# Kernel optimization log

Measured on AMD Instinct MI355X. Metric: run time of the kernel, lower is better.

Reference implementation:

```python
import math
import jax, jax.numpy as jnp
from jax import lax
import numpy as np

D_MODEL = 1024
BATCH = 8
SEQ = 2048
DEPTH = 1
DEC_BATCH = 128
DEC_SEQ = 1

D_MIX = D_MODEL
HG_WIDTH = D_MIX // 2
GDN_WIDTH = D_MIX - HG_WIDTH
HG_HEADS = 4
HG_KEY = 128
HG_VAL = HG_WIDTH // HG_HEADS
GDN_HEADS = 4
GDN_DK = 128
GDN_DV = GDN_WIDTH // GDN_HEADS
CONV_W = 4
CHUNK = 64
EPS = 1e-6

SPLITS = (HG_HEADS * HG_KEY, HG_HEADS * HG_KEY, HG_WIDTH, HG_WIDTH,
          GDN_HEADS * GDN_DK, GDN_HEADS * GDN_DK, GDN_WIDTH, GDN_WIDTH,
          GDN_HEADS, GDN_HEADS)
D_IN = sum(SPLITS)
SPLIT_POINTS = tuple(int(v) for v in np.cumsum(SPLITS)[:-1])
CONV_CH = 2 * GDN_HEADS * GDN_DK + GDN_WIDTH


def rmsnorm(x, w):
    x32 = x.astype(jnp.float32)
    y = x32 * lax.rsqrt(jnp.mean(x32 * x32, axis=-1, keepdims=True) + EPS)
    return (y * w.astype(jnp.float32)).astype(x.dtype)


def l2norm(x):
    return x * lax.rsqrt(jnp.sum(x * x, axis=-1, keepdims=True) + EPS)


def _chunks(a):
    B, T = a.shape[:2]
    a = a.reshape((B, T // CHUNK, CHUNK) + a.shape[2:])
    return jnp.moveaxis(jnp.moveaxis(a, 1, 0), 2, 3)


def _unchunks(o):
    n, B, H, C, V = o.shape
    return jnp.moveaxis(jnp.moveaxis(o, 0, 1), 3, 2).reshape(B, n * C, H, V)


def hgrn2_chunked(q, k, v, log_f, s0):
    causal = jnp.tril(jnp.ones((CHUNK, CHUNK), dtype=bool))

    def step(s, inp):
        qc, kc, vc, lfc = inp
        b = jnp.cumsum(lfc, axis=2)
        diff = b[:, :, :, None, :] - b[:, :, None, :, :]
        decay = jnp.exp(jnp.where(causal[:, :, None], diff, -jnp.inf))
        scores = jnp.einsum('bhtk,bhtsk,bhsk->bhts', qc, decay, kc)
        o = (jnp.einsum('bhts,bhsv->bhtv', scores, vc)
             + jnp.einsum('bhtk,bhkv->bhtv', qc * jnp.exp(b), s))
        b_last = b[:, :, -1:, :]
        s_new = (jnp.exp(b_last[:, :, 0, :])[..., None] * s
                 + jnp.einsum('bhsk,bhsv->bhkv', kc * jnp.exp(b_last - b), vc))
        return s_new, o

    s_fin, o = lax.scan(step, s0, (_chunks(q), _chunks(k), _chunks(v), _chunks(log_f)))
    return _unchunks(o), s_fin


def hgrn2_recurrent(q, k, v, log_f, s0):
    def step(s, inp):
        qt, kt, vt, lft = inp
        s = jnp.exp(lft)[..., None] * s + kt[..., None] * vt[:, :, None, :]
        return s, jnp.einsum('bhk,bhkv->bhv', qt, s)

    tm = lambda a: jnp.moveaxis(a, 1, 0)
    s_fin, o = lax.scan(step, s0, (tm(q), tm(k), tm(v), tm(log_f)))
    return jnp.moveaxis(o, 0, 1), s_fin


def gdn_chunked(q, k, v, beta, g, s0):
    causal = jnp.tril(jnp.ones((CHUNK, CHUNK), dtype=bool))
    strict = jnp.tril(jnp.ones((CHUNK, CHUNK), dtype=bool), k=-1)
    eye = jnp.eye(CHUNK, dtype=jnp.float32)
    V = v.shape[-1]

    def step(s, inp):
        qc, kc, vc, bc, gc = inp
        G = jnp.cumsum(gc, axis=-1)
        diff = G[..., :, None] - G[..., None, :]
        L = jnp.exp(jnp.where(causal, diff, -jnp.inf))
        kb = kc * bc[..., None]
        A = jnp.where(strict, jnp.einsum('bhtk,bhsk->bhts', kb, kc) * L, 0.0) + eye
        rhs = jnp.concatenate([vc * bc[..., None], kb * jnp.exp(G)[..., None]], axis=-1)
        sol = lax.linalg.triangular_solve(A, rhs, left_side=True, lower=True,
                                          unit_diagonal=True)
        u = sol[..., :V] - jnp.einsum('bhtk,bhkv->bhtv', sol[..., V:], s)
        attn = jnp.einsum('bhtk,bhsk->bhts', qc, kc) * L
        o = (jnp.einsum('bhtk,bhkv->bhtv', qc * jnp.exp(G)[..., None], s)
             + jnp.einsum('bhts,bhsv->bhtv', attn, u))
        G_last = G[..., -1:]
        s_new = (jnp.exp(G_last)[..., None] * s
                 + jnp.einsum('bhsk,bhsv->bhkv', kc * jnp.exp(G_last - G)[..., None], u))
        return s_new, o

    s_fin, o = lax.scan(step, s0, (_chunks(q), _chunks(k), _chunks(v),
                                   _chunks(beta), _chunks(g)))
    return _unchunks(o), s_fin


def gdn_recurrent(q, k, v, beta, g, s0):
    def step(s, inp):
        qt, kt, vt, bt, gt = inp
        s = jnp.exp(gt)[..., None, None] * s
        delta = (vt - jnp.einsum('bhk,bhkv->bhv', kt, s)) * bt[..., None]
        s = s + kt[..., None] * delta[:, :, None, :]
        return s, jnp.einsum('bhk,bhkv->bhv', qt, s)

    tm = lambda a: jnp.moveaxis(a, 1, 0)
    s_fin, o = lax.scan(step, s0, (tm(q), tm(k), tm(v), tm(beta), tm(g)))
    return jnp.moveaxis(o, 0, 1), s_fin


def hybrid_mixer(h, w_in, conv_w, lb, a_log, dt_bias, hg_norm, gdn_norm, w_out,
                 s_hg, s_gdn, conv_prev, chunked):
    f32 = jnp.float32
    B, T, _ = h.shape
    p = jnp.einsum('btd,de->bte', h, w_in).astype(f32)
    hq, hf, hi, hz, gq, gk, gv, gz, gb, ga = jnp.split(p, SPLIT_POINTS, axis=-1)

    fg = lb + (1.0 - lb) * jax.nn.sigmoid(hf)
    hg_q = hq.reshape(B, T, HG_HEADS, HG_KEY)
    hg_k = (1.0 - fg).reshape(B, T, HG_HEADS, HG_KEY)
    hg_lf = jnp.log(fg).reshape(B, T, HG_HEADS, HG_KEY)
    hg_v = hi.reshape(B, T, HG_HEADS, HG_VAL)

    qkv = jnp.concatenate([gq, gk, gv], axis=-1)
    padded = jnp.concatenate([conv_prev.astype(f32), qkv], axis=1)
    cw = conv_w.astype(f32)
    conv = sum(padded[:, j:j + T] * cw[j] for j in range(CONV_W))
    qkv_c = jax.nn.silu(conv)
    new_conv = padded[:, T:]
    cq, ck, cv = jnp.split(qkv_c, (GDN_HEADS * GDN_DK, 2 * GDN_HEADS * GDN_DK), axis=-1)
    gdn_q = l2norm(cq.reshape(B, T, GDN_HEADS, GDN_DK)) * (GDN_DK ** -0.5)
    gdn_k = l2norm(ck.reshape(B, T, GDN_HEADS, GDN_DK))
    gdn_v = cv.reshape(B, T, GDN_HEADS, GDN_DV)
    beta = jax.nn.sigmoid(gb)
    g = -jnp.exp(a_log.astype(f32)) * jax.nn.softplus(ga + dt_bias.astype(f32))

    s_hg = s_hg.astype(f32)
    s_gdn = s_gdn.astype(f32)
    if chunked:
        o_hg, s_hg_new = hgrn2_chunked(hg_q, hg_k, hg_v, hg_lf, s_hg)
        o_gdn, s_gdn_new = gdn_chunked(gdn_q, gdn_k, gdn_v, beta, g, s_gdn)
    else:
        o_hg, s_hg_new = hgrn2_recurrent(hg_q, hg_k, hg_v, hg_lf, s_hg)
        o_gdn, s_gdn_new = gdn_recurrent(gdn_q, gdn_k, gdn_v, beta, g, s_gdn)

    o_hg = rmsnorm(o_hg, hg_norm) * jax.nn.silu(hz.reshape(B, T, HG_HEADS, HG_VAL))
    o_gdn = rmsnorm(o_gdn, gdn_norm) * jax.nn.silu(gz.reshape(B, T, GDN_HEADS, GDN_DV))
    o = jnp.concatenate([o_hg.reshape(B, T, HG_WIDTH), o_gdn.reshape(B, T, GDN_WIDTH)], axis=-1)
    out = jnp.einsum('bte,ed->btd', o.astype(h.dtype), w_out)
    return out.astype(h.dtype), s_hg_new, s_gdn_new, new_conv


def setup_inputs(seed: int = 0) -> dict:
    key = jax.random.key(seed)
    ks = jax.random.split(key, 16)
    f32 = jnp.float32
    x_prompt = jax.random.normal(ks[0], (BATCH, SEQ, D_MODEL), f32)
    x_sample = jax.random.normal(ks[1], (DEC_BATCH, DEC_SEQ, D_MODEL), f32)
    state_hgrn = jax.random.normal(ks[2], (DEPTH, DEC_BATCH, HG_HEADS, HG_KEY, HG_VAL), f32) * 0.5
    state_gdn = jax.random.normal(ks[3], (DEPTH, DEC_BATCH, GDN_HEADS, GDN_DK, GDN_DV), f32) * (GDN_DK ** -0.5)
    state_gdn_conv = jax.random.normal(ks[4], (DEPTH, DEC_BATCH, CONV_W - 1, CONV_CH), f32)
    norm_w = 1.0 + 0.01 * jax.random.normal(ks[5], (DEPTH, D_MODEL), f32)
    w_in = jax.random.normal(ks[6], (DEPTH, D_MODEL, D_IN), f32) * (D_MODEL ** -0.5)
    hg_lb_logits = 0.1 * jax.random.normal(ks[7], (DEPTH + 1, HG_HEADS * HG_KEY), f32)
    conv_w = jax.random.normal(ks[8], (DEPTH, CONV_W, CONV_CH), f32) * (CONV_W ** -0.5)
    gdn_a_log = jnp.log(jax.random.uniform(ks[9], (DEPTH, GDN_HEADS), f32, 1.0, 16.0))
    dt = jnp.exp(jax.random.uniform(ks[10], (DEPTH, GDN_HEADS), f32, math.log(1e-3), math.log(1e-1)))
    gdn_dt_bias = dt + jnp.log(-jnp.expm1(-dt))
    hg_out_norm = 1.0 + 0.01 * jax.random.normal(ks[11], (DEPTH, HG_VAL), f32)
    gdn_out_norm = 1.0 + 0.01 * jax.random.normal(ks[12], (DEPTH, GDN_DV), f32)
    w_out = jax.random.normal(ks[13], (DEPTH, D_MIX, D_MODEL), f32) * (D_MIX ** -0.5)
    final_norm = 1.0 + 0.01 * jax.random.normal(ks[14], (D_MODEL,), f32)
    return {"x_prompt": x_prompt, "x_sample": x_sample,
            "state_hgrn": state_hgrn, "state_gdn": state_gdn, "state_gdn_conv": state_gdn_conv,
            "norm_w": norm_w, "w_in": w_in, "hg_lb_logits": hg_lb_logits, "conv_w": conv_w,
            "gdn_a_log": gdn_a_log, "gdn_dt_bias": gdn_dt_bias,
            "hg_out_norm": hg_out_norm, "gdn_out_norm": gdn_out_norm,
            "w_out": w_out, "final_norm": final_norm}


def reference(x_prompt, x_sample, state_hgrn, state_gdn, state_gdn_conv,
              norm_w, w_in, hg_lb_logits, conv_w, gdn_a_log, gdn_dt_bias,
              hg_out_norm, gdn_out_norm, w_out, final_norm):
    f32 = jnp.float32
    lower_bounds = jnp.cumsum(jax.nn.softmax(hg_lb_logits.astype(f32), axis=0), axis=0)
    hp, hs = x_prompt, x_sample
    p_hg, p_gdn, p_conv, s_hg_l, s_gdn_l, s_conv_l = [], [], [], [], [], []
    for l in range(DEPTH):
        lb = lower_bounds[l]
        z_hg = jnp.zeros((BATCH, HG_HEADS, HG_KEY, HG_VAL), f32)
        z_gdn = jnp.zeros((BATCH, GDN_HEADS, GDN_DK, GDN_DV), f32)
        z_conv = jnp.zeros((BATCH, CONV_W - 1, CONV_CH), f32)
        dp, a, b, c = hybrid_mixer(rmsnorm(hp, norm_w[l]), w_in[l], conv_w[l], lb,
                                   gdn_a_log[l], gdn_dt_bias[l], hg_out_norm[l],
                                   gdn_out_norm[l], w_out[l], z_hg, z_gdn, z_conv, True)
        hp = hp + dp
        p_hg.append(a.astype(x_prompt.dtype))
        p_gdn.append(b.astype(x_prompt.dtype))
        p_conv.append(c.astype(x_prompt.dtype))
        ds, a, b, c = hybrid_mixer(rmsnorm(hs, norm_w[l]), w_in[l], conv_w[l], lb,
                                   gdn_a_log[l], gdn_dt_bias[l], hg_out_norm[l],
                                   gdn_out_norm[l], w_out[l], state_hgrn[l], state_gdn[l],
                                   state_gdn_conv[l], False)
        hs = hs + ds
        s_hg_l.append(a.astype(state_hgrn.dtype))
        s_gdn_l.append(b.astype(state_gdn.dtype))
        s_conv_l.append(c.astype(state_gdn_conv.dtype))
    y_prompt = rmsnorm(hp, final_norm)
    y_sample = rmsnorm(hs, final_norm)
    new_hgrn_prompt = jnp.stack(p_hg, axis=0)
    new_gdn_prompt = jnp.stack(p_gdn, axis=0)
    new_conv_prompt = jnp.stack(p_conv, axis=0)
    new_hgrn_sample = jnp.stack(s_hg_l, axis=0)
    new_gdn_sample = jnp.stack(s_gdn_l, axis=0)
    new_conv_sample = jnp.stack(s_conv_l, axis=0)
    return (y_prompt, y_sample, new_hgrn_prompt, new_gdn_prompt, new_conv_prompt,
            new_hgrn_sample, new_gdn_sample, new_conv_sample)
```

## Files before the change

kernel.hip:

```cpp
#include <hip/hip_runtime.h>
#include <hip/hip_cooperative_groups.h>
#include <cstdio>
namespace cg = cooperative_groups;

#ifndef MEGA
#define MEGA 1
#define PROBE_GEMM 0
#define PROBE_SYNC 0
#define PROBE_G 0
#define DUP_MASK 0
#endif

typedef unsigned short u16;
using bf16x8 = __attribute__((ext_vector_type(8))) short;
using f32x4 = __attribute__((ext_vector_type(4))) float;
using u32x4 = __attribute__((ext_vector_type(4))) unsigned;
using u32x2 = __attribute__((ext_vector_type(2))) unsigned;

#define NTH 512
constexpr int MP = 16384, MS = 128, MT = 16512, DM = 1024, DIN = 4104, PQW = 2560;
constexpr float EPS = 1e-6f;
constexpr int LDK = 1088;
constexpr size_t LDS_BYTES = 139264;

// ... 518 lines not shown
  }
  u16 qraw[16], vraw[16];
  {
    const u16* qp0 = PQ + (size_t)(r0 + part * 16) * PQW + h * 128 + col;
#pragma unroll
    for (int i = 0; i < 16; ++i) { qraw[i] = qp0[(size_t)i * PQW]; vraw[i] = qp0[(size_t)i * PQW + 512]; }
  }
  RAW_BARRIER();
  {
    float off = 0.f, blast = 0.f;
#pragma unroll
    for (int pp = 0; pp < 4; ++pp) { float t = ps[pp * 128 + col]; blast += t; if (pp < part) off += t; }
    u16* qsout = QS + ((size_t)idx * 64 + part * 16) * 128 + col;
    float kkv[16];
#pragma unroll
    for (int i = 0; i < 16; ++i) {
      const float bb = bcum[i] + off;
      const int row = part * 16 + i;
      const float q = bf2f(qraw[i]);
      qsout[i * 128] = f2bf(q * __expf(bb));
      qt[row * 136 + col] = f2bf(q * __expf(bb - blast));
      kkv[i] = (1.f - __expf(lfv[i])) * __expf(blast - bb);
      kt[row * 136 + col] = f2bf(kkv[i]);
    }
#pragma unroll
    for (int hh = 0; hh < 2; ++hh) {
      *(u32x4*)(ktT + col * 72 + part * 16 + hh * 8) =
          u32x4{pack2(kkv[hh * 8 + 0], kkv[hh * 8 + 1]), pack2(kkv[hh * 8 + 2], kkv[hh * 8 + 3]),
                pack2(kkv[hh * 8 + 4], kkv[hh * 8 + 5]), pack2(kkv[hh * 8 + 6], kkv[hh * 8 + 7])};
      *(u32x4*)(vT + col * 72 + part * 16 + hh * 8) =
          u32x4{(unsigned)vraw[hh * 8 + 0] | ((unsigned)vraw[hh * 8 + 1] << 16), (unsigned)vraw[hh * 8 + 2] | ((unsigned)vraw[hh * 8 + 3] << 16),
                (unsigned)vraw[hh * 8 + 4] | ((unsigned)vraw[hh * 8 + 5] << 16), (unsigned)vraw[hh * 8 + 6] | ((unsigned)vraw[hh * 8 + 7] << 16)};
    }
    if (part == 0) DVEC[idx * 128 + col] = __expf(blast);
  }
  RAW_BARRIER();
  {
    const int tr = w >> 1;
    bf16x8 a[4];
#pragma unroll
    for (int ks = 0; ks < 4; ++ks) a[ks] = frag(qt, tr * 16, 136, ks * 32, lane);
#pragma unroll
    for (int tci = 0; tci < 2; ++tci) {
      const int tc = (w & 1) * 2 + tci;
      f32x4 acc = {0.f, 0.f, 0.f, 0.f};
#pragma unroll
      for (int ks = 0; ks < 4; ++ks) acc = mfma16(a[ks], frag(kt, tc * 16, 136, ks * 32, lane), acc);
#pragma unroll
      for (int j = 0; j < 4; ++j) {
        const int t = tr * 16 + lq * 4 + j, s = tc * 16 + lr;
        sc[t * 72 + s] = f2bf(t >= s ? acc[j] : 0.f);
      }
    }
  }
  RAW_BARRIER();
  {
    const int tr = w >> 1;
    const bf16x8 a0 = frag(sc, tr * 16, 72, 0, lane), a1 = frag(sc, tr * 16, 72, 32, lane);
#pragma unroll
    for (int tci = 0; tci < 4; ++tci) {
      const int tc = (w & 1) * 4 + tci;
      f32x4 acc = {0.f, 0.f, 0.f, 0.f};
      acc = mfma16(a0, frag(vT, tc * 16, 72, 0, lane), acc);
      acc = mfma16(a1, frag(vT, tc * 16, 72, 32, lane), acc);
      {
        float v[4] = {acc[0], acc[1], acc[2], acc[3]};
        quad_transpose(v, lane);
        store4_bf16(O0 + ((size_t)idx * 64 + tr * 16 + lq * 4 + (lane & 3)) * 128 + tc * 16 + (lr & 12), v);
      }
    }
  }
  {
    const int tr = w;
    const bf16x8 a0 = frag(ktT, tr * 16, 72, 0, lane), a1 = frag(ktT, tr * 16, 72, 32, lane);
#pragma unroll
    for (int tc = 0; tc < 8; ++tc) {
      f32x4 acc = {0.f, 0.f, 0.f, 0.f};
      acc = mfma16(a0, frag(vT, tc * 16, 72, 0, lane), acc);
      acc = mfma16(a1, frag(vT, tc * 16, 72, 32, lane), acc);
      {
        float v[4] = {acc[0], acc[1], acc[2], acc[3]};
        quad_transpose(v, lane);
        store4_bf16(NB + ((size_t)idx * 128 + tr * 16 + lq * 4 + (lane & 3)) * 128 + tc * 16 + (lr & 12), v);
      }
    }
  }
  RAW_BARRIER();
}

constexpr int ASTR = 68;
template <int J>
struct SolveCol {
  static __device__ __forceinline__ void run(f32x4 (&x)[16], const f32x4 (&a)[16], const float* AT) {
    if constexpr (J < 63) {
      f32x4 an[16];
      if constexpr (J + 1 < 63) {
#pragma unroll
        for (int B = (J + 2) / 4; B < 16; ++B) an[B] = *(const f32x4*)(AT + (J + 1) * ASTR + B * 4);
      }
      __builtin_amdgcn_sched_barrier(0);
      const float xj = x[J / 4][J % 4];
#pragma unroll
      for (int B = (J + 1) / 4; B < 16; ++B) x[B] -= a[B] * xj;
      __builtin_amdgcn_sched_barrier(0);
      SolveCol<J + 1>::run(x, an, AT);
    }
  }
};

__device__ void gdn_item(const Params& p, char* smem, int idx) {
  const int tid = opaque_tid(), lane = tid & 63, w = tid >> 6;
  const int lr = lane & 15, lq = lane >> 4;
  const int h = idx & 3, c = (idx >> 2) & 31, b = idx >> 7;
  const int r0 = b * 2048 + c * 64;
  const u16* PQ = (const u16*)(p.ws + W_PQ);
  const float* BETA = (const float*)(p.ws + W_BETA);
  const float* GDEC = (const float*)(p.ws + W_GDEC);
  u16* QS = (u16*)(p.ws + W_QS);
  u16* O0 = (u16*)(p.ws + W_H);
  u16* NB = (u16*)(p.out);
  u16* MNEG = (u16*)(p.ws + W_MNEG);
  float* DSC = (float*)(p.ws + W_DSC);
  u16* kb = (u16*)smem;
  u16* qb = kb + 64 * 136;
  u16* vS = qb + 64 * 136;
  float* Asol = (float*)(vS + 64 * 128);
  u16* attn = (u16*)(Asol + 64 * ASTR);
  u16* khT = attn + 64 * 72;
  u16* WT = khT + 128 * 72;
  u16* U0T = WT + 128 * 72;
  float* gc = (float*)(U0T + 128 * 72);
  float* bet = gc + 64;

  if (w == 0) {
    float g = GDEC[(size_t)(r0 + lane) * 4 + h];
#pragma unroll
    for (int o = 1; o < 64; o <<= 1) { float t = __shfl_up(g, o, 64); if (lane >= o) g += t; }
    gc[lane] = g;
    bet[lane] = BETA[(size_t)(r0 + lane) * 4 + h];
  }
  for (int rep_ = 0; rep_ < ((PROBE_G & 1) ? 2 : 1); ++rep_)
  {
    const int chq = 1024 + h * 128 + 2 * lane;
    const int cwq = h * 128 + 2 * lane;
    float cw[3][4][2];
#pragma unroll
    for (int ty = 0; ty < 3; ++ty)
#pragma unroll
      for (int j = 0; j < 4; ++j) {
        float2 t2 = *(const float2*)(p.conv_w + j * 1536 + ty * 512 + cwq);
        cw[ty][j][0] = t2.x; cw[ty][j][1] = t2.y;
      }
    float win[3][3][2];
    const int t0 = w * 8;
#pragma unroll
    for (int a = 0; a < 3; ++a) {
      const int rr = t0 - 3 + a;
      const bool valid = (c > 0) || (rr >= 0);
#pragma unroll
      for (int ty = 0; ty < 3; ++ty) {
        unsigned u = 0;
        if (valid) u = *(const unsigned*)(PQ + (ptrdiff_t)(r0 + rr) * PQW + chq + ty * 512);
        win[ty][a][0] = bf2f((u16)(u & 0xffff)); win[ty][a][1] = bf2f((u16)(u >> 16));
      }
    }
#pragma unroll
    for (int tt = 0; tt < 8; ++tt) {
      const int t = t0 + tt;
      float cv[3][2];
#pragma unroll
      for (int ty = 0; ty < 3; ++ty) {
        unsigned u = *(const unsigned*)(PQ + (size_t)(r0 + t) * PQW + chq + ty * 512);
        float c0 = bf2f((u16)(u & 0xffff)), c1 = bf2f((u16)(u >> 16));
        float s0 = cw[ty][0][0] * win[ty][0][0] + cw[ty][1][0] * win[ty][1][0] + cw[ty][2][0] * win[ty][2][0] + cw[ty][3][0] * c0;
        float s1 = cw[ty][0][1] * win[ty][0][1] + cw[ty][1][1] * win[ty][1][1] + cw[ty][2][1] * win[ty][2][1] + cw[ty][3][1] * c1;
        win[ty][0][0] = win[ty][1][0]; win[ty][0][1] = win[ty][1][1];
        win[ty][1][0] = win[ty][2][0]; win[ty][1][1] = win[ty][2][1];
        win[ty][2][0] = c0; win[ty][2][1] = c1;
        cv[ty][0] = siluf_(s0); cv[ty][1] = siluf_(s1);
      }
      float ssq = wave_sum(cv[0][0] * cv[0][0] + cv[0][1] * cv[0][1]);
      float ssk = wave_sum(cv[1][0] * cv[1][0] + cv[1][1] * cv[1][1]);
      const float rq = rsqrtf(ssq + EPS) * 0.08838834764831845f;
      const float rk = rsqrtf(ssk + EPS);
      *(unsigned*)(qb + t * 136 + 2 * lane) = pack2(cv[0][0] * rq, cv[0][1] * rq);
      *(unsigned*)(kb + t * 136 + 2 * lane) = pack2(cv[1][0] * rk, cv[1][1] * rk);
      *(unsigned*)(vS + t * 128 + 2 * lane) = pack2(cv[2][0], cv[2][1]);
    }
  }
  RAW_BARRIER();
  {
    const int which = w >> 2, tr = w & 3;
    const u16* Asrc = which ? qb : kb;
    bf16x8 a[4];
#pragma unroll
    for (int ks = 0; ks < 4; ++ks) a[ks] = frag(Asrc, tr * 16, 136, ks * 32, lane);
#pragma unroll
    for (int tc = 0; tc < 4; ++tc) {
      f32x4 acc = {0.f, 0.f, 0.f, 0.f};
#pragma unroll
      for (int ks = 0; ks < 4; ++ks) acc = mfma16(a[ks], frag(kb, tc * 16, 136, ks * 32, lane), acc);
#pragma unroll
      for (int j = 0; j < 4; ++j) {
        const int t = tr * 16 + lq * 4 + j, s = tc * 16 + lr;
        const float L = __expf(fminf(gc[t] - gc[s], 0.f));
        if (which == 0) Asol[s * ASTR + t] = (t > s) ? bet[t] * acc[j] * L : 0.f;
        else attn[t * 72 + s] = f2bf((t >= s) ? acc[j] * L : 0.f);
      }
    }
  }
  RAW_BARRIER();
  for (int rep_ = 0; rep_ < ((PROBE_G & 2) ? 2 : 1); ++rep_) {
  if (tid < 256) {
    f32x4 x[16];
    if (tid < 128) {
#pragma unroll
      for (int s = 0; s < 64; ++s) { x[s >> 2][s & 3] = bf2f(vS[s * 128 + tid]) * bet[s]; if ((s & 7) == 7) __builtin_amdgcn_sched_barrier(0); }
    } else {
#pragma unroll
      for (int s = 0; s < 64; ++s) { x[s >> 2][s & 3] = bf2f(kb[s * 136 + tid - 128]) * bet[s] * __expf(gc[s]); if ((s & 7) == 7) __builtin_amdgcn_sched_barrier(0); }
    }
    {
      f32x4 a0[16];
#pragma unroll
      for (int B = 0; B < 16; ++B) a0[B] = *(const f32x4*)(Asol + B * 4);
      SolveCol<0>::run(x, a0, Asol);
    }
    u16* dst = (tid < 128) ? (U0T + tid * 72) : (WT + (tid - 128) * 72);
#pragma unroll
    for (int s8 = 0; s8 < 8; ++s8) {
      *(u32x4*)(dst + s8 * 8) = u32x4{pack2(x[2 * s8][0], x[2 * s8][1]), pack2(x[2 * s8][2], x[2 * s8][3]),
                                      pack2(x[2 * s8 + 1][0], x[2 * s8 + 1][1]), pack2(x[2 * s8 + 1][2], x[2 * s8 + 1][3])};
    }
  } else {
    const float glast = gc[63];
    const int e0 = tid - 256;
#pragma unroll 4
    for (int i = 0; i < 32; ++i) {
      const int e = e0 + 256 * i;
      const int s = e & 63, kd = e >> 6;
      khT[kd * 72 + s] = f2bf(bf2f(kb[s * 136 + kd]) * __expf(glast - gc[s]));
    }
  }
  RAW_BARRIER();
  }
  for (int rep_ = 0; rep_ < ((PROBE_G & 4) ? 2 : 1); ++rep_) {
  {
    const int tr = w & 3, half = w >> 2;
    const u16* Bsrc = half ? U0T : WT;
    const bf16x8 a0 = frag(attn, tr * 16, 72, 0, lane), a1 = frag(attn, tr * 16, 72, 32, lane);
#pragma unroll 2
    for (int tc = 0; tc < 8; ++tc) {
      f32x4 acc = {0.f, 0.f, 0.f, 0.f};
      acc = mfma16(a0, frag(Bsrc, tc * 16, 72, 0, lane), acc);
      acc = mfma16(a1, frag(Bsrc, tc * 16, 72, 32, lane), acc);
      {
        float v[4];
#pragma unroll
        for (int j = 0; j < 4; ++j) {
          const int t = tr * 16 + lq * 4 + j, n = tc * 16 + lr;
          v[j] = half == 0 ? bf2f(qb[t * 136 + n]) * __expf(gc[t]) - acc[j] : acc[j];
        }
        quad_transpose(v, lane);
        const size_t o = ((size_t)(1024 + idx) * 64 + tr * 16 + lq * 4 + (lane & 3)) * 128 + tc * 16 + (lr & 12);
        store4_bf16((half == 0 ? QS : O0) + o, v);
      }
    }
  }
  {
    const int tr = w;
    const bf16x8 a0 = frag(khT, tr * 16, 72, 0, lane), a1 = frag(khT, tr * 16, 72, 32, lane);
#pragma unroll 2
    for (int tc = 0; tc < 16; ++tc) {
      const u16* Bsrc = tc < 8 ? WT : U0T;
      const int tcc = tc & 7;
      f32x4 acc = {0.f, 0.f, 0.f, 0.f};
      acc = mfma16(a0, frag(Bsrc, tcc * 16, 72, 0, lane), acc);
      acc = mfma16(a1, frag(Bsrc, tcc * 16, 72, 32, lane), acc);
      {
        float v[4];
#pragma unroll
        for (int j = 0; j < 4; ++j) v[j] = tc < 8 ? -acc[j] : acc[j];
        quad_transpose(v, lane);
        const size_t o = (size_t)(tr * 16 + lq * 4 + (lane & 3)) * 128 + tcc * 16 + (lr & 12);
        store4_bf16((tc < 8 ? MNEG + (size_t)idx * 16384 : NB + (size_t)(1024 + idx) * 16384) + o, v);
      }
    }
  }
  }
  if (tid < 128) ((float*)(p.ws + W_DVEC))[(size_t)(1024 + idx) * 128 + tid] = __expf(gc[63]);
  RAW_BARRIER();
}

__device__ void phase2(const Params& p, char* smem, int bid, int nb) {
  for (int it = bid; it < 2048; it += nb) {
    if (it >= 1024) { gdn_item(p, smem, it - 1024); if (DUP_MASK & 2048) gdn_item(p, smem, it - 1024); }
    else { hgrn_item(p, smem, it); if (DUP_MASK & 1024) hgrn_item(p, smem, it); }
  }
}

struct ScanRegs {
  bf16x8 Aq[4];
  bf16x8 Am[4];
  u32x2 o0, nn0, nn1;
  f32x4 dd;
};

template <int TYPE>
__device__ __forceinline__ void scan_load(ScanRegs& r, const Params& p, int idx, unsigned qoff, unsigned ooff, unsigned moff,
                                          unsigned noff, unsigned doff) {
  const int ii = __builtin_amdgcn_readfirstlane(idx);
  const int ti = TYPE * 1024 + ii;
  const u16* QSb = (const u16*)(p.ws + W_QS) + (size_t)ti * 8192;
  const u16* O0b = (const u16*)(p.ws + W_H) + (size_t)ti * 8192;
  const u16* NBb = (const u16*)(p.out) + (size_t)ti * 16384;
#pragma unroll
  for (int ks = 0; ks < 4; ++ks) r.Aq[ks] = *(const bf16x8*)(QSb + (qoff + ks * 32));
  r.o0 = *(const u32x2*)(O0b + ooff);
  r.nn0 = *(const u32x2*)(NBb + noff);
  r.nn1 = *(const u32x2*)(NBb + (noff + 16));
  if (TYPE == 1) {
    const u16* Mb = (const u16*)(p.ws + W_MNEG) + (size_t)ii * 16384;
#pragma unroll
    for (int ks = 0; ks < 4; ++ks) r.Am[ks] = *(const bf16x8*)(Mb + (moff + ks * 32));
  }
  r.dd = *(const f32x4*)((const float*)(p.ws + W_DVEC) + (size_t)ti * 128 + doff);
}
__device__ __forceinline__ void unpack4(u32x2 u, float (&v)[4]) {
  v[0] = bf2f((u16)(u[0] & 0xffff)); v[1] = bf2f((u16)(u[0] >> 16));
  v[2] = bf2f((u16)(u[1] & 0xffff)); v[3] = bf2f((u16)(u[1] >> 16));
}

template <int TYPE>
__device__ void scan_unit(const Params& p, char* smem, int rem) {
  const int tid = opaque_tid(), lane = tid & 63, w = tid >> 6;
  const int lr = lane & 15, lq = lane >> 4;
  const int b = rem >> 4, h = (rem >> 2) & 3, vs2 = rem & 3;
  const int tr = lq * 4 + (lane & 3), tc4 = lr & 12;
  const int otr = w & 3, otc = w >> 2;
  float* OPRE = (float*)(p.ws + W_PQ);
  u16* SbT = (u16*)smem;
  for (int i = tid; i < 2 * 32 * 136; i += 512) SbT[i] = 0;
  f32x4 S0 = {0.f, 0.f, 0.f, 0.f}, S1 = {0.f, 0.f, 0.f, 0.f};
  const unsigned qoff = (unsigned)((otr * 16 + lr) * 128 + lq * 8);
  const unsigned ooff = (unsigned)((otr * 16 + tr) * 128 + vs2 * 32 + otc * 16 + tc4);
  const unsigned moff = (unsigned)((w * 16 + lr) * 128 + lq * 8);
  const unsigned noff = (unsigned)((w * 16 + tr) * 128 + vs2 * 32 + tc4);
  const unsigned doff = (unsigned)(w * 16 + lq * 4);
  float* const orow = OPRE + (size_t)(b * 2048 + otr * 16 + tr) * 1024 + TYPE * 512 + h * 128 + vs2 * 32 + otc * 16 + tc4;
  ScanRegs r0, r1, r2, r3;
  const int idx0 = (b * 32) * 4 + h;
  scan_load<TYPE>(r0, p, idx0 + 0, qoff, ooff, moff, noff, doff);
  scan_load<TYPE>(r1, p, idx0 + 4, qoff, ooff, moff, noff, doff);
  scan_load<TYPE>(r2, p, idx0 + 8, qoff, ooff, moff, noff, doff);
  scan_load<TYPE>(r3, p, idx0 + 12, qoff, ooff, moff, noff, doff);
  __builtin_amdgcn_sched_barrier(0);
#define SCAN_STEP(R, c) { \
    RAW_BARRIER(); \
    const u16* Sb = SbT + ((c) & 1) * 32 * 136 + lr * 136 + lq * 8; \
    bf16x8 B0[4], B1[4], Bo[4]; \
    _Pragma("unroll") for (int ks = 0; ks < 4; ++ks) { \
      B0[ks] = *(const bf16x8*)(Sb + ks * 32); \
      B1[ks] = *(const bf16x8*)(Sb + 16 * 136 + ks * 32); \
      Bo[ks] = *(const bf16x8*)(Sb + otc * 16 * 136 + ks * 32); } \
    { \
      float ov[4]; unpack4(R.o0, ov); quad_transpose(ov, lane); \
      f32x4 acc = {ov[0], ov[1], ov[2], ov[3]}; \
      _Pragma("unroll") for (int ks = 0; ks < 4; ++ks) acc = mfma16(R.Aq[ks], Bo[ks], acc); \
      float o[4] = {acc[0], acc[1], acc[2], acc[3]}; \
      quad_transpose(o, lane); \
      *(f32x4*)(orow + (size_t)(c) * 65536) = f32x4{o[0], o[1], o[2], o[3]}; \
    } \
    float n0[4], n1[4]; unpack4(R.nn0, n0); unpack4(R.nn1, n1); \
    quad_transpose(n0, lane); quad_transpose(n1, lane); \
    f32x4 T0, T1; \
    _Pragma("unroll") for (int j = 0; j < 4; ++j) { T0[j] = R.dd[j] * S0[j] + n0[j]; T1[j] = R.dd[j] * S1[j] + n1[j]; } \
    if (TYPE == 1) { _Pragma("unroll") for (int ks = 0; ks < 4; ++ks) { T0 = mfma16(R.Am[ks], B0[ks], T0); T1 = mfma16(R.Am[ks], B1[ks], T1); } } \
    S0 = T0; S1 = T1; \
    u16* Sw = SbT + (((c) + 1) & 1) * 32 * 136 + lr * 136 + w * 16 + lq * 4; \
    *(u32x2*)(Sw) = u32x2{pack2(S0[0], S0[1]), pack2(S0[2], S0[3])}; \
    *(u32x2*)(Sw + 16 * 136) = u32x2{pack2(S1[0], S1[1]), pack2(S1[2], S1[3])}; \
    __builtin_amdgcn_sched_barrier(0); \
    scan_load<TYPE>(R, p, idx0 + (((c) + 4 < 32) ? (c) + 4 : 31) * 4, qoff, ooff, moff, noff, doff); \
    __builtin_amdgcn_sched_barrier(0); \
  }
  for (int c0 = 0; c0 < 32; c0 += 4) {
    SCAN_STEP(r0, c0)
    SCAN_STEP(r1, c0 + 1)
    SCAN_STEP(r2, c0 + 2)
    SCAN_STEP(r3, c0 + 3)
  }
#undef SCAN_STEP
  float* so = p.out + (TYPE ? O_GDP : O_HGP) + (size_t)(b * 4 + h) * 16384 + (w * 16 + tr) * 128 + vs2 * 32 + tc4;
  {
    float sv[4] = {S0[0], S0[1], S0[2], S0[3]};
    quad_transpose(sv, lane);
    *(f32x4*)(so) = f32x4{sv[0], sv[1], sv[2], sv[3]};
    float sw[4] = {S1[0], S1[1], S1[2], S1[3]};
    quad_transpose(sw, lane);
    *(f32x4*)(so + 16) = f32x4{sw[0], sw[1], sw[2], sw[3]};
  }
  __syncthreads();
}

__device__ void sample_item(const Params& p, char* smem, int it) {
  const int tid = opaque_tid(), lane = tid & 63, w = tid >> 6;
  const int type = it >> 9, b = (it >> 2) & 127, h = it & 3;
  const int row = MP + b;
  const u16* PQ = (const u16*)(p.ws + W_PQ);
  const float* LF = (const float*)(p.ws + W_LF);
  const float* BETA = (const float*)(p.ws + W_BETA);
  const float* GDEC = (const float*)(p.ws + W_GDEC);
  float* OPRE = (float*)(p.ws + W_PQ);
  float* fq = (float*)smem;
  float* fk = fq + 128;
  float* fv = fk + 128;
  float* fe = fv + 128;
  float* red = fe + 128;
  float* sc = red + 1024;
  const int n = tid & 127, kp = tid >> 7;
  if (type == 0) {
    if (tid < 128) {
      const float lf = LF[(size_t)row * 512 + h * 128 + tid];
      const float f = __expf(lf);
      fe[tid] = f;
      fk[tid] = 1.f - f;
      fq[tid] = bf2f(PQ[(size_t)row * PQW + h * 128 + tid]);
      fv[tid] = bf2f(PQ[(size_t)row * PQW + 512 + h * 128 + tid]);
    }
    __syncthreads();
    const float* S = p.state_hgrn + ((size_t)(b * 4 + h) * 128) * 128;
    float* So = p.out + O_HGS + ((size_t)(b * 4 + h) * 128) * 128;
    const float vn = fv[n];
    float o = 0.f;
#pragma unroll
    for (int i = 0; i < 32; ++i) {
      const int k = kp * 32 + i;
      const float sn = fe[k] * S[k * 128 + n] + fk[k] * vn;
      So[k * 128 + n] = sn;
      o += fq[k] * sn;
    }
    red[kp * 128 + n] = o;
    __syncthreads();
    if (tid < 128) OPRE[(size_t)row * 1024 + h * 128 + tid] = red[tid] + red[128 + tid] + red[256 + tid] + red[384 + tid];
    __syncthreads();
  } else {
    const float* cprev = p.state_conv + (size_t)b * 3 * 1536;
    if (tid < 384) {
      const int ty = tid >> 7, cc = tid & 127;
      const int ch = ty * 512 + h * 128 + cc;
      const float p0 = cprev[ch], p1 = cprev[1536 + ch], p2 = cprev[3072 + ch];
      const float nw = bf2f(PQ[(size_t)row * PQW + 1024 + ch]);
      const float s = p.conv_w[ch] * p0 + p.conv_w[1536 + ch] * p1 + p.conv_w[3072 + ch] * p2 + p.conv_w[4608 + ch] * nw;
      fq[ty * 128 + cc] = siluf_(s);
      p.out[O_CVS + (size_t)(b * 3 + 0) * 1536 + ch] = p1;
      p.out[O_CVS + (size_t)(b * 3 + 1) * 1536 + ch] = p2;
    }
    __syncthreads();
    if (w < 2) {
      const float a0 = fq[w * 128 + lane], a1 = fq[w * 128 + 64 + lane];
      const float ss = wave_sum(a0 * a0 + a1 * a1);
      if (lane == 0) sc[w] = ss;
    }
    __syncthreads();
    const float rq = rsqrtf(sc[0] + EPS) * 0.08838834764831845f;
    const float rk = rsqrtf(sc[1] + EPS);
    __syncthreads();
    if (tid < 128) fq[tid] *= rq;
    else if (tid < 256) fk[tid - 128] *= rk;
    __syncthreads();
    if (w == 0) {
      const float qk = wave_sum(fq[lane] * fk[lane] + fq[64 + lane] * fk[64 + lane]);
      if (lane == 0) sc[2] = qk;
    }
    const float eg = __expf(GDEC[(size_t)row * 4 + h]);
    const float beta = BETA[(size_t)row * 4 + h];
    const float* S = p.state_gdn + ((size_t)(b * 4 + h) * 128) * 128;
    float* So = p.out + O_GDS + ((size_t)(b * 4 + h) * 128) * 128;
    float sd[32];
    float ks_ = 0.f, qs_ = 0.f;
#pragma unroll
    for (int i = 0; i < 32; ++i) {
      const int k = kp * 32 + i;
      sd[i] = eg * S[k * 128 + n];
      ks_ += fk[k] * sd[i];
      qs_ += fq[k] * sd[i];
    }
    red[kp * 128 + n] = ks_;
    red[512 + kp * 128 + n] = qs_;
    __syncthreads();
    const float kS = red[n] + red[128 + n] + red[256 + n] + red[384 + n];
    const float delta = (fv[n] - kS) * beta;
#pragma unroll
    for (int i = 0; i < 32; ++i) {
      const int k = kp * 32 + i;
      So[k * 128 + n] = sd[i] + fk[k] * delta;
    }
    if (tid < 128) {
      const float qS = red[512 + n] + red[640 + n] + red[768 + n] + red[896 + n];
      OPRE[(size_t)row * 1024 + 512 + h * 128 + n] = qS + sc[2] * delta;
    }
    __syncthreads();
  }
}

__device__ void sample_block4(const Params& p, char* smem, int bid) {
  const int tid = opaque_tid(), lane = tid & 63, w = tid >> 6;
  const u16* PQ = (const u16*)(p.ws + W_PQ);
  const float* LF = (const float*)(p.ws + W_LF);
  const float* BETA = (const float*)(p.ws + W_BETA);
  const float* GDEC = (const float*)(p.ws + W_GDEC);
  float* OPRE = (float*)(p.ws + W_PQ);
  float* vec = (float*)smem;
  float* red = vec + 2048;
  float* sc = red + 1024;
  if (tid < 256) {
    const int j = tid >> 7, c = tid & 127;
    const int it = bid + 256 * j, b = (it >> 2) & 127, h = it & 3, row = MP + b;
    const float f = __expf(LF[(size_t)row * 512 + h * 128 + c]);
    vec[(j * 4 + 0) * 128 + c] = bf2f(PQ[(size_t)row * PQW + h * 128 + c]);
    vec[(j * 4 + 1) * 128 + c] = 1.f - f;
    vec[(j * 4 + 2) * 128 + c] = bf2f(PQ[(size_t)row * PQW + 512 + h * 128 + c]);
    vec[(j * 4 + 3) * 128 + c] = f;
  }
  for (int e = tid; e < 768; e += 512) {
    const int j = 2 + e / 384, r = e % 384, ty = r >> 7, cc = r & 127;
    const int it = bid + 256 * j, b = (it >> 2) & 127, h = it & 3, row = MP + b;
    const int ch = ty * 512 + h * 128 + cc;
    const float* cprev = p.state_conv + (size_t)b * 3 * 1536;
    const float p0 = cprev[ch], p1 = cprev[1536 + ch], p2 = cprev[3072 + ch];
    const float nw = bf2f(PQ[(size_t)row * PQW + 1024 + ch]);
    const float s = p.conv_w[ch] * p0 + p.conv_w[1536 + ch] * p1 + p.conv_w[3072 + ch] * p2 + p.conv_w[4608 + ch] * nw;
    vec[(j * 4 + ty) * 128 + cc] = siluf_(s);
    p.out[O_CVS + (size_t)(b * 3 + 0) * 1536 + ch] = p1;
    p.out[O_CVS + (size_t)(b * 3 + 1) * 1536 + ch] = p2;
  }
  __syncthreads();
  if (w < 4) {
    const int j = 2 + (w >> 1), which = w & 1;
    const float a0 = vec[(j * 4 + which) * 128 + lane], a1 = vec[(j * 4 + which) * 128 + 64 + lane];
    const float ss = wave_sum(a0 * a0 + a1 * a1);
    if (lane == 0) sc[j * 4 + which] = ss;
  }
  __syncthreads();
  {
    const int j = 2 + (tid >> 8), which = (tid >> 7) & 1, c = tid & 127;
    const float r = which == 0 ? rsqrtf(sc[j * 4 + 0] + EPS) * 0.08838834764831845f : rsqrtf(sc[j * 4 + 1] + EPS);
    vec[(j * 4 + which) * 128 + c] *= r;
  }
  __syncthreads();
  if (w < 2) {
    const int j = 2 + w;
    const float qk = wave_sum(vec[(j * 4 + 0) * 128 + lane] * vec[(j * 4 + 1) * 128 + lane] +
                              vec[(j * 4 + 0) * 128 + 64 + lane] * vec[(j * 4 + 1) * 128 + 64 + lane]);
    if (lane == 0) sc[j * 4 + 2] = qk;
  }
  __syncthreads();
  const int n = tid & 127, kp = tid >> 7;
  float cur[32], nxt[32];
  {
    const int it = bid, b = (it >> 2) & 127, h = it & 3;
    const float* S = p.state_hgrn + ((size_t)(b * 4 + h) * 128) * 128;
#pragma unroll
    for (int i = 0; i < 32; ++i) cur[i] = S[(kp * 32 + i) * 128 + n];
  }
#pragma unroll
  for (int j = 0; j < 4; ++j) {
    const int it = bid + 256 * j, b = (it >> 2) & 127, h = it & 3, row = MP + b;
    if (j < 3) {
      const int it2 = bid + 256 * (j + 1), b2 = (it2 >> 2) & 127, h2 = it2 & 3;
      const float* S2 = ((j + 1) < 2 ? p.state_hgrn : p.state_gdn) + ((size_t)(b2 * 4 + h2) * 128) * 128;
#pragma unroll
      for (int i = 0; i < 32; ++i) nxt[i] = S2[(kp * 32 + i) * 128 + n];
    }
    const float* fq = vec + (j * 4 + 0) * 128;
    const float* fk = vec + (j * 4 + 1) * 128;
    const float* fv = vec + (j * 4 + 2) * 128;
    const float* fe = vec + (j * 4 + 3) * 128;
    if (j < 2) {
      float* So = p.out + O_HGS + ((size_t)(b * 4 + h) * 128) * 128;
      const float vn = fv[n];
      float o = 0.f;
#pragma unroll
      for (int i = 0; i < 32; ++i) {
        const int k = kp * 32 + i;
        const float sn = fe[k] * cur[i] + fk[k] * vn;
        So[k * 128 + n] = sn;
        o += fq[k] * sn;
      }
      red[kp * 128 + n] = o;
      __syncthreads();
      if (tid < 128) OPRE[(size_t)row * 1024 + h * 128 + tid] = red[tid] + red[128 + tid] + red[256 + tid] + red[384 + tid];
      __syncthreads();
    } else {
      float* So = p.out + O_GDS + ((size_t)(b * 4 + h) * 128) * 128;
      const float eg = __expf(GDEC[(size_t)row * 4 + h]);
      const float beta = BETA[(size_t)row * 4 + h];
      float ks_ = 0.f, qs_ = 0.f;
#pragma unroll
      for (int i = 0; i < 32; ++i) {
        const int k = kp * 32 + i;
        cur[i] *= eg;
        ks_ += fk[k] * cur[i];
        qs_ += fq[k] * cur[i];
      }
      red[kp * 128 + n] = ks_;
      red[512 + kp * 128 + n] = qs_;
      __syncthreads();
      const float kS = red[n] + red[128 + n] + red[256 + n] + red[384 + n];
      const float delta = (fv[n] - kS) * beta;
#pragma unroll
      for (int i = 0; i < 32; ++i) {
        const int k = kp * 32 + i;
        So[k * 128 + n] = cur[i] + fk[k] * delta;
      }
      if (tid < 128) {
        const float qS = red[512 + n] + red[640 + n] + red[768 + n] + red[896 + n];
        OPRE[(size_t)row * 1024 + 512 + h * 128 + n] = qS + sc[j * 4 + 2] * delta;
      }
      __syncthreads();
    }
#pragma unroll
    for (int i = 0; i < 32; ++i) cur[i] = nxt[i];
  }
}

#define XB_TICKET(j) (3456 + 16 * (j))
__device__ void phase3(const Params& p, char* smem, int bid, int nb) {
  volatile LAS unsigned* st = (volatile LAS unsigned*)(unsigned)(size_t)(smem + LDS_BYTES - 16);
  unsigned* bar = (unsigned*)(p.ws + W_BAR);
  if (threadIdx.x == 0) {
    unsigned ok = (nb == 256) ? 1u : 0u, rank = 0u;
    const unsigned x = xb_xcc_id();
    unsigned npop = 0u;
    for (unsigned j = 0; j < 16; ++j) {
      const unsigned c = xb_ld(&bar[XB_XCNT(j)]);
      if (c != 0u) { ++npop; if (c != 32u) ok = 0u; if (j < x) ++rank; }
    }
    if (npop != 8u) ok = 0u;
    unsigned ticket = 0u;
    if (ok) ticket = xb_add(&bar[XB_TICKET(x)], 1u);
    st[2] = ok ? (0x100u | (rank << 5) | (ticket & 31u)) : 0u;
  }
  __syncthreads();
  const unsigned place = st[2];
  __syncthreads();
  if (place) {
    const int r = (place >> 5) & 7, t = place & 31;
    const int g = (t >> 2) * 8 + r;
    const int uu = (g << 2) | (t & 3);
    if (uu < 128) scan_unit<0>(p, smem, uu); else scan_unit<1>(p, smem, uu - 128);
    if (DUP_MASK & 256) { if (uu < 128) scan_unit<0>(p, smem, uu); else scan_unit<1>(p, smem, uu - 128); }
    if (uu < 128) {
      const int rankH = r * 16 + t;
      sample_block4(p, smem, rankH);
      sample_block4(p, smem, rankH + 128);
    }
    return;
  }
  for (int u = bid; u < 256; u += nb) {
    int uu = u;
    if (nb == 256) {
      const int xcd = u & 7, j = u >> 3;
      uu = ((xcd * 8 + (j >> 2)) << 2) | (j & 3);
    }
    if (uu < 128) scan_unit<0>(p, smem, uu); else scan_unit<1>(p, smem, uu - 128);
  }
  if (nb == 256) {
    if ((bid & 7) < 4) {
      const int rank = (bid >> 3) * 4 + (bid & 3);
      sample_block4(p, smem, rank);
      sample_block4(p, smem, rank + 128);
    }
  } else {
    for (int it = bid; it < 1024; it += nb) sample_item(p, smem, it);
  }
}

__device__ void phase4(const Params& p, int bid, int nb) {
  const int tid = opaque_tid(), lane = tid & 63, w = tid >> 6;
  const float* OPRE = (const float*)(p.ws + W_PQ);
  const u16* GATES = (const u16*)(p.ws + W_GATES);
  u16* A2 = (u16*)(p.ws + W_QS);
  constexpr int NG = MT / 8;
  for (int g = bid; g < NG; g += 2 * nb) {
    const bool two = (g + nb) < NG;
    const int rows[2] = {g * 8 + w, (two ? g + nb : g) * 8 + w};
    f32x4 v[2][4];
    u32x2 gt[2][4];
#pragma unroll
    for (int r = 0; r < 2; ++r)
#pragma unroll
      for (int i = 0; i < 4; ++i) {
        const int col = i * 256 + lane * 4;
        v[r][i] = *(const f32x4*)(OPRE + (size_t)rows[r] * 1024 + col);
// ... 159 lines not shown
```

Baseline: 618.6 us.

## Specialize scan waves so only half compute chunk outputs, reusing state fragments

The chunked scan is split by wave role. Waves 0-3 compute both 16-column halves of the intra-chunk output, reusing the B0/B1 state fragments already read for the state update. Waves 4-7 do only the state recurrence and skip the Q and O0 loads entirely. This removes the separate Bo LDS reads and the redundant Q loads in half the waves. The cost is that the output MFMAs pile up on four waves, which lengthens their share of each barrier-separated step.

```diff
diff --git a/kernel.hip b/kernel.hip
--- a/kernel.hip
+++ b/kernel.hip
@@ -844,21 +844,24 @@
 struct ScanRegs {
   bf16x8 Aq[4];
   bf16x8 Am[4];
-  u32x2 o0, nn0, nn1;
+  u32x2 o0, o1, nn0, nn1;
   f32x4 dd;
 };
 
-template <int TYPE>
+template <int TYPE, int ROLE>
 __device__ __forceinline__ void scan_load(ScanRegs& r, const Params& p, int idx, unsigned qoff, unsigned ooff, unsigned moff,
                                           unsigned noff, unsigned doff) {
   const int ii = __builtin_amdgcn_readfirstlane(idx);
   const int ti = TYPE * 1024 + ii;
-  const u16* QSb = (const u16*)(p.ws + W_QS) + (size_t)ti * 8192;
-  const u16* O0b = (const u16*)(p.ws + W_H) + (size_t)ti * 8192;
   const u16* NBb = (const u16*)(p.out) + (size_t)ti * 16384;
-#pragma unroll
-  for (int ks = 0; ks < 4; ++ks) r.Aq[ks] = *(const bf16x8*)(QSb + (qoff + ks * 32));
-  r.o0 = *(const u32x2*)(O0b + ooff);
+  if (ROLE == 0) {
+    const u16* QSb = (const u16*)(p.ws + W_QS) + (size_t)ti * 8192;
+    const u16* O0b = (const u16*)(p.ws + W_H) + (size_t)ti * 8192;
+#pragma unroll
+    for (int ks = 0; ks < 4; ++ks) r.Aq[ks] = *(const bf16x8*)(QSb + (qoff + ks * 32));
+    r.o0 = *(const u32x2*)(O0b + ooff);
+    r.o1 = *(const u32x2*)(O0b + (ooff + 16));
+  }
   r.nn0 = *(const u32x2*)(NBb + noff);
   r.nn1 = *(const u32x2*)(NBb + (noff + 16));
   if (TYPE == 1) {
@@ -873,45 +876,39 @@
   v[2] = bf2f((u16)(u[1] & 0xffff)); v[3] = bf2f((u16)(u[1] >> 16));
 }
 
-template <int TYPE>
-__device__ void scan_unit(const Params& p, char* smem, int rem) {
-  const int tid = opaque_tid(), lane = tid & 63, w = tid >> 6;
+template <int TYPE, int ROLE>
+__device__ __forceinline__ void scan_steps(const Params& p, u16* SbT, int lane, int w, int b, int h, int vs2, f32x4& S0, f32x4& S1) {
   const int lr = lane & 15, lq = lane >> 4;
-  const int b = rem >> 4, h = (rem >> 2) & 3, vs2 = rem & 3;
   const int tr = lq * 4 + (lane & 3), tc4 = lr & 12;
-  const int otr = w & 3, otc = w >> 2;
   float* OPRE = (float*)(p.ws + W_PQ);
-  u16* SbT = (u16*)smem;
-  for (int i = tid; i < 2 * 32 * 136; i += 512) SbT[i] = 0;
-  f32x4 S0 = {0.f, 0.f, 0.f, 0.f}, S1 = {0.f, 0.f, 0.f, 0.f};
-  const unsigned qoff = (unsigned)((otr * 16 + lr) * 128 + lq * 8);
-  const unsigned ooff = (unsigned)((otr * 16 + tr) * 128 + vs2 * 32 + otc * 16 + tc4);
+  const unsigned qoff = (unsigned)((w * 16 + lr) * 128 + lq * 8);
+  const unsigned ooff = (unsigned)((w * 16 + tr) * 128 + vs2 * 32 + tc4);
   const unsigned moff = (unsigned)((w * 16 + lr) * 128 + lq * 8);
   const unsigned noff = (unsigned)((w * 16 + tr) * 128 + vs2 * 32 + tc4);
   const unsigned doff = (unsigned)(w * 16 + lq * 4);
-  float* const orow = OPRE + (size_t)(b * 2048 + otr * 16 + tr) * 1024 + TYPE * 512 + h * 128 + vs2 * 32 + otc * 16 + tc4;
+  float* const orow = OPRE + (size_t)(b * 2048 + w * 16 + tr) * 1024 + TYPE * 512 + h * 128 + vs2 * 32 + tc4;
   ScanRegs r0, r1, r2, r3;
   const int idx0 = (b * 32) * 4 + h;
-  scan_load<TYPE>(r0, p, idx0 + 0, qoff, ooff, moff, noff, doff);
-  scan_load<TYPE>(r1, p, idx0 + 4, qoff, ooff, moff, noff, doff);
-  scan_load<TYPE>(r2, p, idx0 + 8, qoff, ooff, moff, noff, doff);
-  scan_load<TYPE>(r3, p, idx0 + 12, qoff, ooff, moff, noff, doff);
+  scan_load<TYPE, ROLE>(r0, p, idx0 + 0, qoff, ooff, moff, noff, doff);
+  scan_load<TYPE, ROLE>(r1, p, idx0 + 4, qoff, ooff, moff, noff, doff);
+  scan_load<TYPE, ROLE>(r2, p, idx0 + 8, qoff, ooff, moff, noff, doff);
+  scan_load<TYPE, ROLE>(r3, p, idx0 + 12, qoff, ooff, moff, noff, doff);
   __builtin_amdgcn_sched_barrier(0);
 #define SCAN_STEP(R, c) { \
     RAW_BARRIER(); \
     const u16* Sb = SbT + ((c) & 1) * 32 * 136 + lr * 136 + lq * 8; \
-    bf16x8 B0[4], B1[4], Bo[4]; \
+    bf16x8 B0[4], B1[4]; \
     _Pragma("unroll") for (int ks = 0; ks < 4; ++ks) { \
       B0[ks] = *(const bf16x8*)(Sb + ks * 32); \
-      B1[ks] = *(const bf16x8*)(Sb + 16 * 136 + ks * 32); \
-      Bo[ks] = *(const bf16x8*)(Sb + otc * 16 * 136 + ks * 32); } \
-    { \
-      float ov[4]; unpack4(R.o0, ov); quad_transpose(ov, lane); \
-      f32x4 acc = {ov[0], ov[1], ov[2], ov[3]}; \
-      _Pragma("unroll") for (int ks = 0; ks < 4; ++ks) acc = mfma16(R.Aq[ks], Bo[ks], acc); \
-      float o[4] = {acc[0], acc[1], acc[2], acc[3]}; \
-      quad_transpose(o, lane); \
+      B1[ks] = *(const bf16x8*)(Sb + 16 * 136 + ks * 32); } \
+    if (ROLE == 0) { \
+      float ov[4], ow[4]; unpack4(R.o0, ov); unpack4(R.o1, ow); quad_transpose(ov, lane); quad_transpose(ow, lane); \
+      f32x4 a0 = {ov[0], ov[1], ov[2], ov[3]}, a1 = {ow[0], ow[1], ow[2], ow[3]}; \
+      _Pragma("unroll") for (int ks = 0; ks < 4; ++ks) { a0 = mfma16(R.Aq[ks], B0[ks], a0); a1 = mfma16(R.Aq[ks], B1[ks], a1); } \
+      float o[4] = {a0[0], a0[1], a0[2], a0[3]}, q[4] = {a1[0], a1[1], a1[2], a1[3]}; \
+      quad_transpose(o, lane); quad_transpose(q, lane); \
       *(f32x4*)(orow + (size_t)(c) * 65536) = f32x4{o[0], o[1], o[2], o[3]}; \
+      *(f32x4*)(orow + (size_t)(c) * 65536 + 16) = f32x4{q[0], q[1], q[2], q[3]}; \
     } \
     float n0[4], n1[4]; unpack4(R.nn0, n0); unpack4(R.nn1, n1); \
     quad_transpose(n0, lane); quad_transpose(n1, lane); \
@@ -923,7 +920,7 @@
     *(u32x2*)(Sw) = u32x2{pack2(S0[0], S0[1]), pack2(S0[2], S0[3])}; \
     *(u32x2*)(Sw + 16 * 136) = u32x2{pack2(S1[0], S1[1]), pack2(S1[2], S1[3])}; \
     __builtin_amdgcn_sched_barrier(0); \
-    scan_load<TYPE>(R, p, idx0 + (((c) + 4 < 32) ? (c) + 4 : 31) * 4, qoff, ooff, moff, noff, doff); \
+    scan_load<TYPE, ROLE>(R, p, idx0 + (((c) + 4 < 32) ? (c) + 4 : 31) * 4, qoff, ooff, moff, noff, doff); \
     __builtin_amdgcn_sched_barrier(0); \
   }
   for (int c0 = 0; c0 < 32; c0 += 4) {
@@ -933,6 +930,19 @@
     SCAN_STEP(r3, c0 + 3)
   }
 #undef SCAN_STEP
+}
+
+template <int TYPE>
+__device__ void scan_unit(const Params& p, char* smem, int rem) {
+  const int tid = opaque_tid(), lane = tid & 63, w = tid >> 6;
+  const int lq = lane >> 4, lr = lane & 15;
+  const int b = rem >> 4, h = (rem >> 2) & 3, vs2 = rem & 3;
+  const int tr = lq * 4 + (lane & 3), tc4 = lr & 12;
+  u16* SbT = (u16*)smem;
+  for (int i = tid; i < 2 * 32 * 136; i += 512) SbT[i] = 0;
+  f32x4 S0 = {0.f, 0.f, 0.f, 0.f}, S1 = {0.f, 0.f, 0.f, 0.f};
+  if (__builtin_amdgcn_readfirstlane(w) < 4) scan_steps<TYPE, 0>(p, SbT, lane, w, b, h, vs2, S0, S1);
+  else scan_steps<TYPE, 1>(p, SbT, lane, w, b, h, vs2, S0, S1);
   float* so = p.out + (TYPE ? O_GDP : O_HGP) + (size_t)(b * 4 + h) * 16384 + (w * 16 + tr) * 128 + vs2 * 32 + tc4;
   {
     float sv[4] = {S0[0], S0[1], S0[2], S0[3]};
```

After: 607.3 us. Within noise of the previous version (-1.8%).
